# Performance work log

Measured on AMD Instinct MI355X. Metric: run time of the kernel, lower is better.

## Reference

```python
import math
import jax
import jax.numpy as jnp
from jax import lax

D_MODEL = 2048
BATCH = 1
SEQ = 8192
DEPTH = 4

GRID_W = 64
CTX_LEN = 256
DA_HEADS = 8
DA_HEAD_DIM = 64
DA_WIDTH = DA_HEADS * 2 * DA_HEAD_DIM
GQ_HEADS = 8
GQ_KV_HEADS = 2
GQ_GROUP = GQ_HEADS // GQ_KV_HEADS
GQ_HEAD_DIM = 128
GQ_WIDTH = GQ_HEADS * GQ_HEAD_DIM
GQ_KV_WIDTH = GQ_KV_HEADS * GQ_HEAD_DIM
S5_WIDTH = 1024
S5_GROUP = 16
S5_GROUPS = S5_WIDTH // S5_GROUP
S5_STATE = 64
S5_MAX_REAL = -1e-4
FFN_HIDDEN = -(-8 * D_MODEL // 768) * 256
N_BRANCH = 3
IN_SPLITS = (DA_WIDTH, 2 * DA_WIDTH, 3 * DA_WIDTH, 3 * DA_WIDTH + GQ_WIDTH, 3 * DA_WIDTH + GQ_WIDTH + GQ_KV_WIDTH, 3 * DA_WIDTH + GQ_WIDTH + 2 * GQ_KV_WIDTH, 3 * DA_WIDTH + GQ_WIDTH + 2 * GQ_KV_WIDTH + S5_WIDTH)
IN_WIDTH = 3 * DA_WIDTH + GQ_WIDTH + 2 * GQ_KV_WIDTH + S5_WIDTH + N_BRANCH * D_MODEL
Q_BLOCK = 128
ROPE_THETA = 10000.0
DEEPNORM_ALPHA = (2 * DEPTH) ** 0.25
DEEPNORM_BETA = (8 * DEPTH) ** -0.25
LN_EPS = 1e-6
RMS_EPS = 1e-6
DA_SUBLN_EPS = 1e-5


def layer_norm(x, g, b):
    xf = x.astype(jnp.float32)
    mu = jnp.mean(xf, axis=-1, keepdims=True)
    var = jnp.mean(jnp.square(xf - mu), axis=-1, keepdims=True)
    y = (xf - mu) * lax.rsqrt(var + LN_EPS)
    return (y * g.astype(jnp.float32) + b.astype(jnp.float32)).astype(x.dtype)


def rms_norm(x, w, eps):
    xf = x.astype(jnp.float32)
    y = xf * lax.rsqrt(jnp.mean(jnp.square(xf), axis=-1, keepdims=True) + eps)
    return (y * w.astype(jnp.float32)).astype(x.dtype)


def axial_rope_tables(rows, dim):
    row = jnp.broadcast_to(jnp.arange(rows, dtype=jnp.float32)[:, None], (rows, GRID_W)).reshape(-1)
    col = jnp.broadcast_to(jnp.arange(GRID_W, dtype=jnp.float32)[None, :], (rows, GRID_W)).reshape(-1)
    axis_dim = dim // 2
    inv_freq = ROPE_THETA ** (-jnp.arange(0, axis_dim, 2, dtype=jnp.float32) / axis_dim)
    ang_r = row[:, None] * inv_freq[None, :]
    ang_c = col[:, None] * inv_freq[None, :]
    ang = jnp.concatenate([ang_r, ang_r, ang_c, ang_c], axis=-1)
    return jnp.cos(ang), jnp.sin(ang)


def apply_axial_rope(z, cos, sin):
    quarter = z.shape[-1] // 4
    z4 = z.reshape(z.shape[:-1] + (2, 2, quarter))
    rot = jnp.stack([-z4[..., 1, :], z4[..., 0, :]], axis=-2).reshape(z.shape)
    cos_b = cos[None, :, None, :]
    sin_b = sin[None, :, None, :]
    return (z.astype(jnp.float32) * cos_b + rot.astype(jnp.float32) * sin_b).astype(z.dtype)


def sweep_query_blocks(fn, qs):
    n = qs[0].shape[-2]
    nb = n // Q_BLOCK
    blocks = tuple(jnp.moveaxis(q.reshape(q.shape[:-2] + (nb, Q_BLOCK, q.shape[-1])), -3, 0) for q in qs)
    out = lax.map(fn, blocks)
    out = jnp.moveaxis(out, 0, -3)
    return out.reshape(out.shape[:-3] + (n, out.shape[-1]))


def diff_attn_core(q1, q2, k1, k2, v, lam):
    scale = DA_HEAD_DIM ** -0.5
    s1 = jnp.einsum('bhqd,bhsd->bhqs', q1, k1).astype(jnp.float32) * scale
    s2 = jnp.einsum('bhqd,bhsd->bhqs', q2, k2).astype(jnp.float32) * scale
    p = jax.nn.softmax(s1, axis=-1) - lam * jax.nn.softmax(s2, axis=-1)
    return jnp.einsum('bhqs,bhsd->bhqd', p.astype(v.dtype), v)


def gqa_core(q, k, v):
    s = jnp.einsum('bkgqd,bksd->bkgqs', q, k).astype(jnp.float32) * (GQ_HEAD_DIM ** -0.5)
    p = jax.nn.softmax(s, axis=-1)
    return jnp.einsum('bkgqs,bksd->bkgqd', p.astype(v.dtype), v)


def s5_discretize(a_re, a_im, log_dt, b_re, b_im):
    a_re = jnp.minimum(a_re, S5_MAX_REAL)
    dt = jnp.exp(log_dt)[:, None]
    mag = jnp.exp(a_re * dt)
    lr = mag * jnp.cos(a_im * dt)
    li = mag * jnp.sin(a_im * dt)
    den = jnp.square(a_re) + jnp.square(a_im)
    nr = lr - 1.0
    cr = (nr * a_re + li * a_im) / den
    ci = (li * a_re - nr * a_im) / den
    bbr = cr[..., None] * b_re - ci[..., None] * b_im
    bbi = cr[..., None] * b_im + ci[..., None] * b_re
    return lr, li, bbr, bbi


def complex_scan_op(e1, e2):
    a1r, a1i, b1r, b1i = e1
    a2r, a2i, b2r, b2i = e2
    return (a1r * a2r - a1i * a2i, a1r * a2i + a1i * a2r,
            a2r * b1r - a2i * b1i + b2r, a2r * b1i + a2i * b1r + b2i)


def s5_scan(u, lr, li, bbr, bbi, s0, reverse):
    br = jnp.einsum('blgh,gph->blgp', u, bbr)
    bi = jnp.einsum('blgh,gph->blgp', u, bbi)
    if s0 is not None:
        s0r, s0i = s0
        idx = u.shape[1] - 1 if reverse else 0
        br = br.at[:, idx].add(lr * s0r - li * s0i)
        bi = bi.at[:, idx].add(lr * s0i + li * s0r)
    ar = jnp.broadcast_to(lr, br.shape)
    ai = jnp.broadcast_to(li, bi.shape)
    _, _, xr, xi = lax.associative_scan(complex_scan_op, (ar, ai, br, bi), reverse=reverse, axis=1)
    return xr, xi


def s5_readout(xr, xi, c_re, c_im):
    return jnp.einsum('blgp,ghp->blgh', xr, c_re) - jnp.einsum('blgp,ghp->blgh', xi, c_im)


def s5_mixer(u, uc, p, need_ctx_out):
    b, n, _ = u.shape
    n_ctx = uc.shape[1]
    uf = u.astype(jnp.float32).reshape(b, n, S5_GROUPS, S5_GROUP)
    ucf = uc.astype(jnp.float32).reshape(b, n_ctx, S5_GROUPS, S5_GROUP)
    d_skip = p['s5_d'].astype(jnp.float32).reshape(S5_GROUPS, S5_GROUP)
    y = uf * d_skip
    yc = ucf * d_skip
    for direction in range(2):
        reverse = direction == 1
        lr, li, bbr, bbi = s5_discretize(p['s5_a_re'][direction].astype(jnp.float32), p['s5_a_im'][direction].astype(jnp.float32), p['s5_log_dt'][direction].astype(jnp.float32), p['s5_b_re'][direction].astype(jnp.float32), p['s5_b_im'][direction].astype(jnp.float32))
        c_re = p['s5_c_re'][direction].astype(jnp.float32)
        c_im = p['s5_c_im'][direction].astype(jnp.float32)
        cxr, cxi = s5_scan(ucf, lr, li, bbr, bbi, None, reverse)
        last = 0 if reverse else n_ctx - 1
        xr, xi = s5_scan(uf, lr, li, bbr, bbi, (cxr[:, last], cxi[:, last]), reverse)
        y = y + s5_readout(xr, xi, c_re, c_im)
        if need_ctx_out:
            yc = yc + s5_readout(cxr, cxi, c_re, c_im)
    y = y.reshape(b, n, S5_WIDTH).astype(u.dtype)
    yc = yc.reshape(b, n_ctx, S5_WIDTH).astype(uc.dtype) if need_ctx_out else None
    return y, yc


def s5_glu(y, p):
    a, g = jnp.split(jax.nn.gelu(y) @ p['w_glu'], 2, axis=-1)
    return a * jax.nn.sigmoid(g)


def swiglu(h, p):
    return (jax.nn.silu(h @ p['w_ffn_gate']) * (h @ p['w_ffn_up'])) @ p['w_ffn_down']


def token_mixer(h, hc, p, lam_init, rope, need_ctx_out):
    b, n, _ = h.shape
    n_ctx = hc.shape[1]
    cos_da, sin_da, cos_gq, sin_gq = rope
    qa, ka, va, qb, kb, vb, u, gt = jnp.split(h @ p['w_in'], IN_SPLITS, axis=-1)
    qac, kac, vac, qbc, kbc, vbc, uc, gtc = jnp.split(hc @ p['w_in'], IN_SPLITS, axis=-1)

    def heads_first(z, n_heads):
        return z.reshape(b, z.shape[1], n_heads, -1).transpose(0, 2, 1, 3)

    def da_qk(z, cos=None, sin=None):
        m = z.shape[1]
        z = z.reshape(b, m, 2 * DA_HEADS, DA_HEAD_DIM)
        if cos is not None:
            z = apply_axial_rope(z, cos, sin)
        z = z.reshape(b, m, DA_HEADS, 2, DA_HEAD_DIM).transpose(0, 3, 2, 1, 4)
        return z[:, 0], z[:, 1]

    q1, q2 = da_qk(qa, cos_da, sin_da)
    k1, k2 = da_qk(ka, cos_da, sin_da)
    q1c, q2c = da_qk(qac)
    k1c, k2c = da_qk(kac)
    v_a = heads_first(va, DA_HEADS)
    v_ac = heads_first(vac, DA_HEADS)
    k1_all = jnp.concatenate([k1, k1c], axis=2)
    k2_all = jnp.concatenate([k2, k2c], axis=2)
    va_all = jnp.concatenate([v_a, v_ac], axis=2)
    lam = (jnp.exp(jnp.sum(p['da_lam_q1'].astype(jnp.float32) * p['da_lam_k1'].astype(jnp.float32)))
           - jnp.exp(jnp.sum(p['da_lam_q2'].astype(jnp.float32) * p['da_lam_k2'].astype(jnp.float32))) + lam_init)

    def da_out(o):
        m = o.shape[2]
        o = rms_norm(o.transpose(0, 2, 1, 3), p['da_subln_w'], DA_SUBLN_EPS) * (1.0 - lam_init)
        return o.reshape(b, m, DA_WIDTH) @ p['w_pa']

    o_a = sweep_query_blocks(lambda qs: diff_attn_core(qs[0], qs[1], k1_all, k2_all, va_all, lam), (q1, q2))
    pa = da_out(o_a)

    def gq_heads(z, n_heads, norm_w, cos=None, sin=None):
        m = z.shape[1]
        z = rms_norm(z.reshape(b, m, n_heads, GQ_HEAD_DIM), norm_w, RMS_EPS)
        if cos is not None:
            z = apply_axial_rope(z, cos, sin)
        return z.transpose(0, 2, 1, 3)

    qg = gq_heads(qb, GQ_HEADS, p['gq_qnorm_w'], cos_gq, sin_gq).reshape(b, GQ_KV_HEADS, GQ_GROUP, n, GQ_HEAD_DIM)
    kg = gq_heads(kb, GQ_KV_HEADS, p['gq_knorm_w'], cos_gq, sin_gq)
    kgc = gq_heads(kbc, GQ_KV_HEADS, p['gq_knorm_w'])
    kg_all = jnp.concatenate([kg, kgc], axis=2)
    vg_c = heads_first(vbc, GQ_KV_HEADS)
    vg_all = jnp.concatenate([heads_first(vb, GQ_KV_HEADS), vg_c], axis=2)

    def gq_out(o):
        m = o.shape[3]
        return o.reshape(b, GQ_HEADS, m, GQ_HEAD_DIM).transpose(0, 2, 1, 3).reshape(b, m, GQ_WIDTH) @ p['w_pb']

    o_b = sweep_query_blocks(lambda qs: gqa_core(qs[0], kg_all, vg_all), (qg,))
    pb = gq_out(o_b)

    y_s5, yc_s5 = s5_mixer(u, uc, p, need_ctx_out)
    pc = s5_glu(y_s5, p)

    g = jax.nn.sigmoid(gt.reshape(b, n, N_BRANCH, D_MODEL))
    out = (g[:, :, 0] * pa + g[:, :, 1] * pb + g[:, :, 2] * pc) @ p['w_o']
    if not need_ctx_out:
        return out, None
    qgc = gq_heads(qbc, GQ_HEADS, p['gq_qnorm_w']).reshape(b, GQ_KV_HEADS, GQ_GROUP, n_ctx, GQ_HEAD_DIM)
# ... rest of the reference not shown
```

## Files before the change

### kernel.hip

```cpp
#include <hip/hip_runtime.h>
#include <cstdio>
#include <cstdint>

#define LAS __attribute__((address_space(3)))
#define GAS __attribute__((address_space(1)))
typedef unsigned short bf16_t;
typedef short bf16x8 __attribute__((ext_vector_type(8)));
typedef short s16x4 __attribute__((ext_vector_type(4)));
typedef float f32x4 __attribute__((ext_vector_type(4)));
typedef float f32x2 __attribute__((ext_vector_type(2)));
typedef float f32x16 __attribute__((ext_vector_type(16)));
typedef unsigned u32x4 __attribute__((ext_vector_type(4)));
typedef unsigned u32x2 __attribute__((ext_vector_type(2)));

constexpr int NT = 8448, NLAT = 8192, NCTX = 256, DM = 2048, NIN = 11776, FF = 5632, NL = 4;
constexpr int C_QA = 0, C_KA = 1024, C_VA = 2048, C_QB = 3072, C_KB = 4096, C_VB = 4352, C_U = 4608, C_G = 5632;
constexpr float DN_ALPHA = 1.6817928305074290f;
constexpr int NWAVES = 8, NTHR = 512;
constexpr int MOD_SLABS = 32;

constexpr size_t al256(size_t x) { return (x + 255) & ~(size_t)255; }
constexpr size_t WS_CTL = 0, CTL_ZERO_BYTES = 1u << 20;
constexpr size_t WS_MODP = CTL_ZERO_BYTES;
constexpr size_t WS_MOD = WS_MODP + al256((size_t)MOD_SLABS * NL * 2 * 12288 * 4);
constexpr size_t WS_LAMV = WS_MOD + al256((size_t)NL * 2 * 12288 * 4);
constexpr size_t WS_ROPE_DA = WS_LAMV + 256;
constexpr size_t WS_ROPE_GQ = WS_ROPE_DA + 128 * 16 * 8;
constexpr size_t WS_LAM = WS_ROPE_GQ + 128 * 32 * 8;
constexpr size_t WS_BB = WS_LAM + (size_t)NL * 2 * 64 * 64 * 16;
constexpr size_t WS_CC = WS_BB + (size_t)NL * 2 * 64 * 128 * 16 * 2;
constexpr size_t WS_F = WS_CC + (size_t)NL * 64 * 16 * 256 * 2;
constexpr size_t WS_W = al256(WS_F + (size_t)2 * 66 * 64 * 64 * 8);
__host__ __device__ constexpr bool win_tile_fp8(int pt) { return !((pt >= 8 && pt < 12) || (pt >= 18 && pt < 22)); }
__host__ __device__ constexpr int win_tile_slot(int pt) { return pt < 8 ? pt : pt < 12 ? pt - 8 : pt < 18 ? pt - 4 : pt < 22 ? pt - 14 : pt - 8; }
__host__ __device__ constexpr int win_fp8_tile(int j) { return j < 8 ? j : j < 14 ? j + 4 : j + 8; }
__host__ __device__ constexpr int win_bf16_tile(int j) { return j < 4 ? j + 8 : j + 14; }
constexpr size_t W_IN = 0;
constexpr size_t W_PAB = W_IN + (size_t)2048 * DM * 2;
constexpr size_t W_GLU = W_PAB + (size_t)4096 * 1024 * 2;
constexpr size_t W_O = W_GLU + (size_t)4096 * 1024 * 2;
constexpr size_t W_GU = W_O + (size_t)DM * DM * 2;
constexpr size_t W_DN = W_GU + (size_t)2 * FF * DM * 2;
constexpr size_t W_IN8 = W_DN + (size_t)DM * FF * 2;
constexpr size_t W_LAYER = W_IN8 + (size_t)9728 * DM;
constexpr size_t WS_XRES = al256(WS_W + NL * W_LAYER);
constexpr size_t WS_H = WS_XRES + (size_t)NT * DM * 4;
constexpr size_t WS_Z = WS_H + (size_t)NT * DM * 2;
constexpr size_t WS_ODA = WS_Z + (size_t)NT * NIN * 2;
constexpr size_t WS_APB = WS_ODA + (size_t)NT * DM * 2;
constexpr size_t WS_AGLU = WS_APB + (size_t)2 * NT * 1024 * 2;
constexpr size_t WS_PG = WS_AGLU + (size_t)NT * 1024 * 2;
constexpr size_t WS_MRG = WS_PG + (size_t)2 * NT * DM * 2;
constexpr size_t WS_T = WS_MRG + (size_t)NT * DM * 2;
constexpr size_t WS_ACT = WS_T + (size_t)NT * DM * 4;
constexpr size_t WS_SLAB = WS_ACT + (size_t)NT * FF * 2;
constexpr int SPLIT_O = 16, SPLIT_D = 22;
constexpr size_t WS_POW = WS_SLAB + (size_t)SPLIT_D * NCTX * DM * 4;
constexpr size_t WS_BBF = WS_POW + (size_t)NL * 2 * 64 * 17 * 64 * 8;
constexpr size_t WS_KTAB = WS_BBF + (size_t)NL * 2 * 64 * 64 * 16 * 8;
constexpr size_t WS_ETAB = WS_KTAB + (size_t)NL * 64 * 2 * 16 * 256 * 4;
constexpr size_t WS_BTAB = WS_ETAB + (size_t)NL * 64 * 256 * 256 * 2;
constexpr size_t WS_AP = WS_BTAB + (size_t)NL * 64 * 256 * 512 * 2;
constexpr size_t WS_S = WS_AP + (size_t)64 * 768 * 512 * 2;
constexpr size_t WS_H8 = WS_S + (size_t)64 * 768 * 256 * 4;
constexpr size_t WS_QB8 = WS_H8 + (size_t)NT * DM;
constexpr size_t WS_KB8 = WS_QB8 + (size_t)NT * 1024;
constexpr size_t WS_QKA8 = WS_KB8 + (size_t)NT * 256;
constexpr size_t WS_VB8T = WS_QKA8 + (size_t)NT * 2048;
constexpr size_t WS_VA8T = WS_VB8T + (size_t)2 * 132 * 128 * 64;
constexpr size_t WS_STATS = WS_VA8T + (size_t)8 * 132 * 128 * 64;
constexpr size_t WS_IDAFF = WS_STATS + (size_t)NLAT * 8;
constexpr size_t WS_END = WS_IDAFF + (size_t)2 * DM * 4;

constexpr int CW_TMO = 0, CW_BAR = 4096;

__device__ __forceinline__ unsigned f2bf(float f) { unsigned u = __builtin_bit_cast(unsigned, f); return (u + 0x7fffu + ((u >> 16) & 1u)) >> 16; }
__device__ __forceinline__ unsigned pk2(float lo, float hi) { return f2bf(lo) | (f2bf(hi) << 16); }
typedef float f32x2_ __attribute__((ext_vector_type(2))); typedef __bf16 bf16x2_ __attribute__((ext_vector_type(2)));
__device__ __forceinline__ unsigned cvt_pk_bf16(float lo, float hi) { const f32x2_ v = {lo, hi}; return __builtin_bit_cast(unsigned, __builtin_convertvector(v, bf16x2_)); }
__device__ __forceinline__ float bflo(unsigned w) { return __builtin_bit_cast(float, w << 16); }
__device__ __forceinline__ float bfhi(unsigned w) { return __builtin_bit_cast(float, w & 0xffff0000u); }
__device__ __forceinline__ void unpack8(u32x4 w, float (&f)[8]) { f[0] = bflo(w.x); f[1] = bfhi(w.x); f[2] = bflo(w.y); f[3] = bfhi(w.y); f[4] = bflo(w.z); f[5] = bfhi(w.z); f[6] = bflo(w.w); f[7] = bfhi(w.w); }
__device__ __forceinline__ u32x4 pack8(const float (&f)[8]) { u32x4 w; w.x = cvt_pk_bf16(f[0], f[1]); w.y = cvt_pk_bf16(f[2], f[3]); w.z = cvt_pk_bf16(f[4], f[5]); w.w = cvt_pk_bf16(f[6], f[7]); return w; }
__device__ __forceinline__ unsigned pk4_fp8(float a, float b, float c, float d) { int w = __builtin_amdgcn_cvt_pk_fp8_f32(a, b, 0, false); w = __builtin_amdgcn_cvt_pk_fp8_f32(c, d, w, true); return (unsigned)w; }
__device__ __forceinline__ float sigmoidf_(float x) { return __builtin_amdgcn_rcpf(1.f + __builtin_amdgcn_exp2f(-1.4426950408889634f * x)); }
__device__ __forceinline__ float siluf_(float x) { return x * sigmoidf_(x); }
__device__ __forceinline__ float gelu_tanh(float x) { const float z = 0.7978845608028654f * (x + 0.044715f * x * x * x); return x * sigmoidf_(2.f * z); }
__device__ __forceinline__ float wave_sum(float v) {
#pragma unroll
    for (int o = 1; o < 64; o <<= 1) v += __shfl_xor(v, o);
    return v;
}
__device__ __forceinline__ int opaque_tid() { int t = threadIdx.x; asm volatile("" : "+v"(t)); return t; }
#define LDS_WAIT() asm volatile("s_waitcnt lgkmcnt(0)" ::: "memory")
#define VM_WAIT() asm volatile("s_waitcnt vmcnt(0)" ::: "memory")

__device__ __forceinline__ void dsincos(double x, double& s, double& c) {
    const double inv2pi = 0.15915494309189533577, twopi = 6.283185307179586476925;
    double r = x * inv2pi; r = r - __builtin_rint(r); r *= twopi;
    double sg = 1.0;
    if (r > 1.5707963267948966) { r = 3.141592653589793 - r; sg = -1.0; } else if (r < -1.5707963267948966) { r = -3.141592653589793 - r; sg = -1.0; }
    const double r2 = r * r;
    double ss = 1.0, cc = 1.0, ts = 1.0, tc = 1.0;
#pragma unroll
    for (int k = 1; k <= 12; ++k) { tc *= -r2 / (double)((2 * k - 1) * (2 * k)); ts *= -r2 / (double)((2 * k) * (2 * k + 1)); cc += tc; ss += ts; }
    s = ss * r; c = sg * cc;
}
__device__ __forceinline__ double dexp(double x) {
    const double n = __builtin_rint(x * 1.4426950408889634);
    const double r = x - n * 0.6931471805599453094;
    double t = 1.0, sum = 1.0;
#pragma unroll
    for (int k = 1; k <= 14; ++k) { t *= r / (double)k; sum += t; }
    return __builtin_ldexp(sum, (int)n);
}

namespace pg8 {
constexpr int BM = 256, BK = 64, HALF = 128, HTB = HALF * BK * 2, STAGE_BYTES = 8 * HTB, NXCD = 8, WGM = 8;
__host__ __device__ __forceinline__ int lds_byte(int r, int c) { const int st = (r >> 4) * 2 + (c >> 5), rr = r & 15, cc = c & 31, ob = rr * 64 + cc * 2; return st * 1024 + (ob ^ (((ob >> 9) & 1) << 5)); }
__host__ __device__ __forceinline__ void stage_rc(int b, int& R, int& C) { const int st = b / 1024, sb = b % 1024, swz = sb ^ (((sb >> 9) & 1) << 5); R = (st >> 1) * 16 + swz / 64; C = (st & 1) * 32 + (swz % 64) / 2; }
__host__ __device__ __forceinline__ int perm32(int rho) { const int n = rho >> 4, i = rho & 15; return 8 * (i >> 2) + 4 * n + (i & 3); }
struct Unit { int pm, pn, kt0, nt; };
struct Gemm { const bf16_t* A; const bf16_t* Bt; int M, N, K, lda, ldb; };
struct StaticOrder {
    int nM, nN, nwg, G, c;
    __host__ __device__ void init(int M, int N, int G_, int c_) { nM = M / BM; nN = N / BM; nwg = nM * nN; G = G_; c = c_; }
    __host__ __device__ bool next(int i, Unit& u) const { const long L = (long)i * G + c; if (L >= nwg) return false; unit((int)L, u); return true; }
    __host__ __device__ void unit(int L, Unit& u) const {
        int wgid = L; { const int q = nwg / NXCD, r = nwg % NXCD, xcd = wgid % NXCD, off = wgid / NXCD; wgid = (xcd < r ? xcd * (q + 1) : r * (q + 1) + (xcd - r) * q) + off; }
        const int nig = WGM * nN, gid = wgid / nig, fm = gid * WGM, gsz = (nM - fm) < WGM ? (nM - fm) : WGM;
        u.pm = fm + ((wgid % nig) % gsz); u.pn = (wgid % nig) / gsz; u.kt0 = 0; u.nt = 0;
    }
    __device__ __forceinline__ void a_ready(const Unit&) const {}
    __device__ __forceinline__ void done(const Unit&) const {}
};
struct WinOrder {
    StaticOrder b;
    __host__ __device__ void init(int M, int N, int G_, int c_) { b.init(M, N, G_, c_); }
    __host__ __device__ bool next(int i, Unit& u) const {
        if (b.G != 256) return b.next(i, u);
        const int c = b.c; int L;
        if (i < 3) L = i * 256 + c;
        else if (i == 3) { if (c >= 240 && c < 248) return false; L = 768 + c; }
        else if (i == 4) { if (c < 230) L = 1024 + c; else if (c < 238) L = 768 + c + 10; else return false; }
        else return false;
        b.unit(L, u); return true;
    }
    __device__ __forceinline__ void a_ready(const Unit&) const {}
    __device__ __forceinline__ void done(const Unit&) const {}
};
struct PairOrder {
    int nM, nwg, G, c;
    __host__ __device__ void init(int nM_, int G_, int c_) { nM = nM_; nwg = 2 * nM_ * 8; G = G_; c = c_; }
    __host__ __device__ bool next(int i, Unit& u) const {
        if (nM == 33 && G == 256) {
            if (i < 2) { const int L = i * 256 + c, which = L >> 8, r = L & 255; u.pm = 33 * which + (r & 31); u.pn = 8 * which + (r >> 5); u.kt0 = 0; u.nt = 0; return true; }
            if (i == 2 && c < 16) { const int which = c >> 3; u.pm = 33 * which + 32; u.pn = 8 * which + (c & 7); u.kt0 = 0; u.nt = 0; return true; }
            return false;
        }
        const long L = (long)i * G + c; if (L >= nwg) return false;
        const int per = nM * 8, which = (int)L / per, r = (int)L % per;
        u.pm = 33 * which + (r % nM); u.pn = 8 * which + (r / nM); u.kt0 = 0; u.nt = 0; return true;
    }
    __device__ __forceinline__ void a_ready(const Unit&) const {}
    __device__ __forceinline__ void done(const Unit&) const {}
};

struct ResSplitOrder {
    StaticOrder lat; int G, c, S, ntS; bool ctx;
    __host__ __device__ void init(int N, int G_, int c_, bool ctx_, int S_, int ntS_) { lat.init(8192, N, G_, c_); G = G_; c = c_; ctx = ctx_; S = S_; ntS = ntS_; }
    __host__ __device__ bool next(int i, Unit& u) const {
        const long L = (long)i * G + c;
        if (L < lat.nwg) return lat.next(i, u);
        const int j = (int)(L - lat.nwg); if (!ctx || j >= 8 * S) return false;
        u.pm = 32; u.pn = j & 7; u.kt0 = (j >> 3) * ntS; u.nt = ntS; return true;
    }
    __device__ __forceinline__ void a_ready(const Unit&) const {}
    __device__ __forceinline__ void done(const Unit&) const {}
};
struct S5Order {
    int nmt, G, c;
    __host__ __device__ void init(int nmt_, int G_, int c_) { nmt = nmt_; G = G_; c = c_; }
    __host__ __device__ bool next(int i, Unit& u) const {
        const long L = (long)i * G + c; if (c < 0 || L >= 64 * nmt) return false;
        const int g = (int)L / nmt, mt = (int)L % nmt; u.pm = 3 * g + mt; u.pn = g; u.kt0 = 0; u.nt = 0; return true;
    }
    __device__ __forceinline__ void a_ready(const Unit&) const {}
    __device__ __forceinline__ void done(const Unit&) const {}
};
template <class Epi, class Sched, bool ALIGN_EPI = false, bool SP2 = false, bool FP8 = false>
__device__ __forceinline__ void gemm_phase(LAS unsigned char* lds, const Gemm g, const Sched& S, const Epi& E) {
    const int tid = opaque_tid(), wid = __builtin_amdgcn_readfirstlane(tid >> 6), lane = tid & 63, wr = wid >> 2, wc = wid & 3, fr = lane & 15, fq = lane >> 4;
    const int K = g.K, nt = K / BK, lda = g.lda ? g.lda : K, ldb = g.ldb ? g.ldb : K;
    unsigned voffA[2], voffB[2];
#pragma unroll
    for (int i = 0; i < 2; ++i) { int R, C; stage_rc(tid * 16 + i * 8192, R, C); const int Rb = Epi::PERM ? ((R & ~31) + perm32(R & 31)) : R;
        voffA[i] = (unsigned)(R * lda + C) * 2u; voffB[i] = (unsigned)(Rb * ldb + C) * 2u; }
    const size_t kstep = (size_t)(BK * 2);
    const size_t hstepA = (size_t)HALF * lda * 2, hstepB = (size_t)HALF * ldb * 2;
    const size_t tstepA = 2 * hstepA, tstepB = 2 * hstepB;
    const unsigned ldsw = (unsigned)wid * 1024u;
    const int aoff = lds_byte(wr * 64 + fr, fq * 8), boff = lds_byte(wc * 32 + fr, fq * 8);
#define PG8_SA(b, h) (((b) * 2 + (h)) * HTB)
#define PG8_SB(b, h) ((4 + (b) * 2 + (h)) * HTB)
#define PG8_STAGE(bufoff, gbase, voff) do { _Pragma("unroll") for (int _i = 0; _i < 2; ++_i) \
        __builtin_amdgcn_global_load_lds((const unsigned*)((const char*)(gbase) + (voff)[_i]), (LAS unsigned*)(lds + (bufoff) + ldsw + _i * 8192), 16, 0, 0); } while (0)
    typedef int v8i_ __attribute__((ext_vector_type(8))); typedef int v4i_ __attribute__((ext_vector_type(4)));
#define PG8_LDA(dst, b, h) do { _Pragma("unroll") for (int m = 0; m < 4; ++m) { const v4i_ lo_ = *(const LAS v4i_*)(lds + PG8_SA(b, h) + aoff + m * 2048), hi_ = *(const LAS v4i_*)(lds + PG8_SA(b, h) + aoff + m * 2048 + 1024); \
        dst[m] = __builtin_shufflevector(lo_, hi_, 0, 1, 2, 3, 4, 5, 6, 7); } } while (0)
#define PG8_LDB(dst, b, h) do { _Pragma("unroll") for (int n = 0; n < 2; ++n) { const v4i_ lo_ = *(const LAS v4i_*)(lds + PG8_SB(b, h) + boff + n * 2048), hi_ = *(const LAS v4i_*)(lds + PG8_SB(b, h) + boff + n * 2048 + 1024); \
        dst[n] = __builtin_shufflevector(lo_, hi_, 0, 1, 2, 3, 4, 5, 6, 7); } } while (0)
#define PG8_HALF(v, k) __builtin_bit_cast(bf16x8, (k) == 0 ? __builtin_shufflevector(v, v, 0, 1, 2, 3) : __builtin_shufflevector(v, v, 4, 5, 6, 7))
#define PG8_MMA(ai, bj, At, Bt) do { __builtin_amdgcn_s_setprio(1); _Pragma("unroll") for (int m = 0; m < 4; ++m) _Pragma("unroll") for (int n = 0; n < 2; ++n) { \
        if constexpr (FP8) asm volatile("v_mfma_scale_f32_16x16x128_f8f6f4 %0, %1, %2, %0, %3, %3 op_sel_hi:[0,0,0]" : "+v"(acc[ai][bj][m][n]) : "v"(Bt[n]), "v"(At[m]), "v"(one_scale));   \
        else { acc[ai][bj][m][n] = __builtin_amdgcn_mfma_f32_16x16x32_bf16(PG8_HALF(Bt[n], 0), PG8_HALF(At[m], 0), acc[ai][bj][m][n], 0, 0, 0); \
               acc[ai][bj][m][n] = __builtin_amdgcn_mfma_f32_16x16x32_bf16(PG8_HALF(Bt[n], 1), PG8_HALF(At[m], 1), acc[ai][bj][m][n], 0, 0, 0); } } \
        __builtin_amdgcn_s_setprio(0); } while (0)
#define PG8_WAIT_V(n) asm volatile("s_waitcnt vmcnt(" #n ")" ::: "memory")
#define PG8_WAIT_L(n) asm volatile("s_waitcnt lgkmcnt(" #n ")" ::: "memory")
#define PG8_BAR __builtin_amdgcn_s_barrier()
#define PG8_SCHED __builtin_amdgcn_sched_barrier(0)
    Unit cur, nxt; int ui = 0;
    if (!S.next(0, cur)) return;
    f32x4 acc[2][2][4][2];
#pragma unroll
    for (int a = 0; a < 2; ++a)
#pragma unroll
        for (int b = 0; b < 2; ++b)
#pragma unroll
            for (int m = 0; m < 4; ++m)
#pragma unroll
                for (int n = 0; n < 2; ++n) acc[a][b][m][n] = (f32x4){0.f, 0.f, 0.f, 0.f};
    v8i_ At[4], B0[2], B1[2]; const int one_scale = 0x7f7f7f7f; (void)one_scale;
    const char* cA = (const char*)g.A + (size_t)cur.pm * tstepA + (size_t)cur.kt0 * kstep; const char* cB = (const char*)g.Bt + (size_t)cur.pn * tstepB + (size_t)cur.kt0 * kstep;
    S.a_ready(cur);
    if constexpr (SP2) {
        PG8_STAGE(PG8_SB(0, 0), cB, voffB); PG8_STAGE(PG8_SB(0, 1), cB + hstepB, voffB); PG8_STAGE(PG8_SA(0, 0), cA, voffA); PG8_STAGE(PG8_SA(0, 1), cA + hstepA, voffA);
        if (wr == 1) PG8_BAR;
        PG8_WAIT_V(2); PG8_BAR;
        PG8_STAGE(PG8_SB(1, 0), cB + kstep, voffB); PG8_STAGE(PG8_SA(1, 0), cA + kstep, voffA); PG8_STAGE(PG8_SB(1, 1), cB + hstepB + kstep, voffB);
        PG8_WAIT_V(6); PG8_BAR;
    } else {
        PG8_STAGE(PG8_SB(0, 0), cB, voffB); PG8_STAGE(PG8_SA(0, 0), cA, voffA); PG8_STAGE(PG8_SB(0, 1), cB + hstepB, voffB); PG8_STAGE(PG8_SA(0, 1), cA + hstepA, voffA);
        if (wr == 1) PG8_BAR;
        PG8_WAIT_V(4); PG8_BAR;
        PG8_STAGE(PG8_SB(1, 0), cB + kstep, voffB); PG8_STAGE(PG8_SA(1, 0), cA + kstep, voffA); PG8_STAGE(PG8_SB(1, 1), cB + hstepB + kstep, voffB);
        PG8_WAIT_V(6); PG8_BAR;
    }
    for (;;) {
        const bool has_next = S.next(ui + 1, nxt);
        const char* nA = has_next ? (const char*)g.A + (size_t)nxt.pm * tstepA + (size_t)nxt.kt0 * kstep : cA; const char* nB = has_next ? (const char*)g.Bt + (size_t)nxt.pn * tstepB + (size_t)nxt.kt0 * kstep : cB;
        const int ntu = cur.nt ? cur.nt : nt;
        for (int t = 0; t < ntu; t += 2) {
            const bool last = (t == ntu - 2);
            const char* a1 = cA + (size_t)(t + 1) * kstep;
            const char* a2 = last ? nA : cA + (size_t)(t + 2) * kstep; const char* b2 = last ? nB : cB + (size_t)(t + 2) * kstep;
            const char* a3 = a2 + kstep; const char* b3 = b2 + kstep;
            if (last && has_next) S.a_ready(nxt);
            if constexpr (SP2) {
            PG8_LDB(B0, 0, 0); PG8_LDB(B1, 0, 1); PG8_SCHED; PG8_LDA(At, 0, 0); PG8_STAGE(PG8_SA(1, 1), a1 + hstepA, voffA);
            PG8_WAIT_V(8); PG8_WAIT_L(0); PG8_BAR; PG8_MMA(0, 0, At, B0); PG8_MMA(0, 1, At, B1); PG8_BAR; PG8_SCHED;
            PG8_LDA(At, 0, 1); PG8_STAGE(PG8_SB(0, 0), b2, voffB); PG8_STAGE(PG8_SB(0, 1), b2 + hstepB, voffB); PG8_STAGE(PG8_SA(0, 0), a2, voffA);
            PG8_WAIT_V(8); PG8_WAIT_L(0); PG8_BAR; PG8_MMA(1, 0, At, B0); PG8_MMA(1, 1, At, B1); PG8_BAR; PG8_SCHED;
            PG8_LDB(B0, 1, 0); PG8_LDB(B1, 1, 1); PG8_SCHED; PG8_LDA(At, 1, 0); PG8_STAGE(PG8_SA(0, 1), a2 + hstepA, voffA);
            PG8_WAIT_V(8); PG8_WAIT_L(0); PG8_BAR; PG8_MMA(0, 0, At, B0); PG8_MMA(0, 1, At, B1); PG8_BAR; PG8_SCHED;
            PG8_LDA(At, 1, 1); PG8_STAGE(PG8_SB(1, 0), b3, voffB); PG8_STAGE(PG8_SB(1, 1), b3 + hstepB, voffB); PG8_STAGE(PG8_SA(1, 0), a3, voffA);
            PG8_WAIT_V(8); PG8_WAIT_L(0); PG8_BAR; PG8_MMA(1, 0, At, B0); PG8_MMA(1, 1, At, B1); PG8_BAR; PG8_SCHED;
            } else {
            PG8_LDB(B0, 0, 0); PG8_SCHED; PG8_LDA(At, 0, 0); PG8_STAGE(PG8_SA(1, 1), a1 + hstepA, voffA);
            PG8_WAIT_L(8); PG8_BAR; PG8_WAIT_L(0); PG8_MMA(0, 0, At, B0); PG8_BAR; PG8_SCHED;
// ... 906 lines not shown
    for (int it = F.gw * 64 + F.lane; it < NL * 2 * 12288; it += F.NGW * 64) { const int j = it % 12288, ls = it / 12288, l = ls >> 1;
        float s = F.in[I_BADA][l * 12288 + j]; const float* P = (const float*)(F.ws + WS_MODP) + (size_t)ls * 12288 + j;
        for (int sl = 0; sl < MOD_SLABS; ++sl) s += P[(size_t)sl * NL * 2 * 12288];
        ((float*)(F.ws + WS_MOD))[it] = s; }
#pragma nounroll
    for (int pass_ = 0; pass_ < 2; ++pass_) {
        if ((pass_ == 0) == ((F.wave & 1) != 0)) {
            for (int it = F.gw * 64 + F.lane; it < NL * 64 * 2 * 256; it += F.NGW * 64) s5_ktab_item(F, it);
            for (int it = F.gw * 64 + F.lane; it < NL * 64 * 256 * 32; it += 4 * F.NGW * 64) { s5_etab_items<4>(F, it, F.NGW * 64, NL * 64 * 256 * 32); s5_gtab_items<4>(F, it, F.NGW * 64, NL * 64 * 256 * 32); }
        } else {
            for (int it = F.gw; it < NL * IT_LAYER; it += F.NGW) convert_item(F, it, wscr);
        }
    }
    GRID_BAR();
    for (int c = F.gw * 64 + F.lane; c < 2 * DM; c += F.NGW * 64) ((float*)(F.ws + WS_IDAFF))[c] = c < DM ? 1.f : 0.f;
#pragma nounroll
    for (int pass_ = 0; pass_ < 2; ++pass_) {
        if ((pass_ == 0) == ((F.wave & 1) != 0)) {
            for (int it = F.gw * 64 + F.lane; it < NL * 64 * 256 * 32; it += 4 * F.NGW * 64) s5_ttab_items<4>(F, it, F.NGW * 64, NL * 64 * 256 * 32);
        } else {
        for (int t = F.gw; t < NT; t += F.NGW) { const bool lat = t < NLAT; const float* md = (const float*)(F.ws + WS_MOD) + (lat ? 0 : 12288);
            const float* xr = lat ? F.in[I_X] + (size_t)t * DM : F.in[I_CTX] + (size_t)(t - NLAT) * DM;
            modulate_row(F.lane, xr, (lat ? (float*)(F.ws + WS_T) : (float*)(F.ws + WS_XRES)) + (size_t)t * DM, (bf16_t*)(F.ws + WS_H) + (size_t)t * DM, (unsigned char*)(F.ws + WS_H8) + (size_t)t * DM, md, md + DM);
            if (lat && F.lane == 0) { f32x2 st = {0.f, 1.f}; *(f32x2*)((float*)(F.ws + WS_STATS) + 2 * t) = st; } }
        }
    }
    GRID_BAR();

    for (int l = 0; l < NL; ++l) {
        GAS unsigned char* wl = F.ws + WS_W + (size_t)l * W_LAYER;
        const bool last = (l == NL - 1);
        const int Mrows = last ? NLAT : NT;
        const float* modl = (const float*)(F.ws + WS_MOD) + (size_t)l * 2 * 12288;
        { int k8_ = DM / 2; asm volatile("" : "+s"(k8_));
          pg8::Gemm g{(const bf16_t*)(F.ws + WS_H8), (const bf16_t*)(wl + W_IN8), NT, 9728, k8_, DM / 2, DM / 2}; pg8::WinOrder S; S.init(NT, 9728, F.G, (int)blockIdx.x);
          pg8::EpiIn E{(bf16_t*)(F.ws + WS_Z), (bf16_t*)(F.ws + WS_AP), 1, 1.f / 64.f};
          pg8::gemm_phase<pg8::EpiIn, pg8::WinOrder, true, true, true>(F.lds, g, S, E); }
        { pg8::Gemm g{(const bf16_t*)(F.ws + WS_H), (const bf16_t*)(wl + W_IN), NT, 2048, DM}; pg8::StaticOrder S; S.init(NT, 2048, F.G, ((int)blockIdx.x + 16) % F.G);
          pg8::EpiIn E{(bf16_t*)(F.ws + WS_Z), (bf16_t*)(F.ws + WS_AP), 0, 1.f};
          pg8::gemm_phase<pg8::EpiIn, pg8::StaticOrder, true, true, false>(F.lds, g, S, E); }
        GRID_BAR();
        for (int t = F.gw; t < NT; t += F.NGW) prep_row(F, l, t);
        for (int t = F.gw; t < 10 * 132 * 4; t += F.NGW) vt8_task(F, t, F.lds + F.wave * 16384);
        { __syncthreads(); int ks_ = 256; asm volatile("" : "+s"(ks_));
          pg8::Gemm g{(const bf16_t*)(F.ws + WS_AP), (const bf16_t*)(F.ws + WS_ETAB) + (size_t)l * 64 * 256 * 256, 64 * 768, 64 * 256, ks_, 512, 256}; pg8::S5Order S; S.init(3, F.G, (int)blockIdx.x);
          pg8::EpiS E{(float*)(F.ws + WS_S)};
          pg8::gemm_phase<pg8::EpiS, pg8::S5Order, true, true>(F.lds, g, S, E); }
        GRID_BAR();
        for (int t = F.gw; t < 128 * 33; t += F.NGW) s5_scan_task<1>(F, l, t);
        {
            const bf16_t* Z = (const bf16_t*)(F.ws + WS_Z);
#define GQ_UNIT(FAST_) att::attn_dense_body<true, FAST_>((const bf16_t*)((const unsigned char*)(F.ws + WS_QB8) + qrow * 1024 + h * 128), (const bf16_t*)((const unsigned char*)(F.ws + WS_KB8) + krow * 256 + (h >> 2) * 128), \
                (const bf16_t*)((const unsigned char*)(F.ws + WS_VB8T) + ((size_t)(h >> 2) * 132 + (krow >> 6)) * 8192), (bf16_t*)(F.ws + WS_APB) + ((size_t)NT + qrow) * 1024 + h * 128, 1024, seq, 0, 1.f, 8.f, (char*)lds_raw)
#define DA_UNIT(FAST_) att::attn_dense_body<false, FAST_>((const bf16_t*)((const unsigned char*)(F.ws + WS_QKA8) + qrow * 2048 + hs * 64), (const bf16_t*)((const unsigned char*)(F.ws + WS_QKA8) + krow * 2048 + 1024 + hs * 64), \
                (const bf16_t*)((const unsigned char*)(F.ws + WS_VA8T) + ((size_t)(hs >> 1) * 132 + (krow >> 6)) * 8192), (bf16_t*)(F.ws + WS_ODA) + qrow * DM + hs * 128, DM, seq, 0, 1.f, 8.f, (char*)lds_raw)
            unsigned redo = 0u, bit = 1u;
            for (int u = (int)blockIdx.x; u < 256 + (last ? 0 : 24); u += F.G, bit <<= 1) { if (u >= 256 && u < 272) continue;
                const bool cx = u >= 256; const int h = cx ? u - 272 : u >> 5, seq = cx ? NCTX : NT; const size_t qrow = cx ? (size_t)NLAT : (size_t)(u & 31) * 256, krow = cx ? (size_t)NLAT : 0;
                if (GQ_UNIT(true)) redo |= bit;
                __syncthreads();
            }
            bit = 1u << 8;
            for (int u = (int)blockIdx.x; u < 512 + (last ? 0 : 16); u += F.G, bit <<= 1) {
                const bool cx = u >= 512; const int hs = cx ? u - 512 : u >> 5, seq = cx ? NCTX : NT; const size_t qrow = cx ? (size_t)NLAT : (size_t)(u & 31) * 256, krow = cx ? (size_t)NLAT : 0;
                if (DA_UNIT(true)) redo |= bit;
                __syncthreads();
            }
            if (redo & 0xffu) { bit = 1u;
                for (int u = (int)blockIdx.x; u < 256 + (last ? 0 : 24); u += F.G, bit <<= 1) { if (!(redo & bit)) continue;
                    const bool cx = u >= 256; const int h = cx ? u - 272 : u >> 5, seq = cx ? NCTX : NT; const size_t qrow = cx ? (size_t)NLAT : (size_t)(u & 31) * 256, krow = cx ? (size_t)NLAT : 0;
                    GQ_UNIT(false); __syncthreads(); } }
            if (redo >> 8) { bit = 1u << 8;
                for (int u = (int)blockIdx.x; u < 512 + (last ? 0 : 16); u += F.G, bit <<= 1) { if (!(redo & bit)) continue;
                    const bool cx = u >= 512; const int hs = cx ? u - 512 : u >> 5, seq = cx ? NCTX : NT; const size_t qrow = cx ? (size_t)NLAT : (size_t)(u & 31) * 256, krow = cx ? (size_t)NLAT : 0;
                    DA_UNIT(false); __syncthreads(); } }
#undef GQ_UNIT
#undef DA_UNIT
        }
        GRID_BAR();
        { const float lam = ((const float*)(F.ws + WS_LAMV))[l]; const float lam_init = 0.8f - 0.6f * __expf(-0.3f * (float)l);
          for (int t = F.gw; t < 128 * 33; t += F.NGW) s5_scan_task<2>(F, l, t);
          for (int t = F.gw; t < Mrows; t += F.NGW) da_combine_row(F, l, t, lam, 1.f - lam_init); }
        GRID_BAR();
        { pg8::Gemm g{(const bf16_t*)(F.ws + WS_APB), (const bf16_t*)(wl + W_PAB), 2 * NT, 4096, 1024}; pg8::PairOrder S; S.init(Mrows / 256, F.G, (int)blockIdx.x);
          pg8::EpiGate E{(const bf16_t*)(F.ws + WS_Z), (bf16_t*)(F.ws + WS_PG)};
          pg8::gemm_phase<pg8::EpiGate, pg8::PairOrder, true, true>(F.lds, g, S, E); }
        {
          int ky_ = 512; asm volatile("" : "+s"(ky_));
          pg8::Gemm g{(const bf16_t*)(F.ws + WS_AP), (const bf16_t*)(F.ws + WS_BTAB) + (size_t)l * 64 * 256 * 512, 64 * 768, 64 * 256, ky_, 512, 512}; pg8::S5Order S;
          S.init(last ? 2 : 3, F.G, (!last && F.G == 256) ? (int)blockIdx.x - 16 : (int)blockIdx.x);
          pg8::EpiY E{(bf16_t*)(F.ws + WS_AGLU), last ? 512 : 528};
          pg8::gemm_phase<pg8::EpiY, pg8::S5Order, true, true>(F.lds, g, S, E); }
        GRID_BAR();
        { pg8::Gemm g{(const bf16_t*)(F.ws + WS_AGLU), (const bf16_t*)(wl + W_GLU), Mrows, 4096, 1024}; pg8::StaticOrder S; S.init(Mrows, 4096, F.G, (int)blockIdx.x);
          pg8::EpiGlu E{(const bf16_t*)(F.ws + WS_Z), (const bf16_t*)(F.ws + WS_PG), (bf16_t*)(F.ws + WS_MRG)};
          pg8::gemm_phase<pg8::EpiGlu, pg8::StaticOrder, true, true>(F.lds, g, S, E); }
        GRID_BAR();
        { pg8::Gemm g{(const bf16_t*)(F.ws + WS_MRG), (const bf16_t*)(wl + W_O), Mrows, DM, DM}; pg8::ResSplitOrder S; S.init(DM, F.G, (int)blockIdx.x, !last, SPLIT_O, (DM / 64) / SPLIT_O);
          const float* pg_ = l == 0 ? (const float*)(F.ws + WS_IDAFF) : F.in[I_LNFG] + (l - 1) * DM; const float* pb_ = l == 0 ? (const float*)(F.ws + WS_IDAFF) + DM : F.in[I_LNFB] + (l - 1) * DM;
          pg8::EpiRes E{(const float*)(F.ws + WS_STATS), pg_, pb_, (float*)(F.ws + WS_T), modl + 2 * DM, modl + 12288 + 2 * DM, (float*)(F.ws + WS_SLAB)};
          pg8::gemm_phase<pg8::EpiRes, pg8::ResSplitOrder, true, true>(F.lds, g, S, E); }
        GRID_BAR();
        {
        for (int t = F.gw; t < NLAT; t += F.NGW)
            ln_row(F.lane, (const float*)(F.ws + WS_T) + (size_t)t * DM, (float*)nullptr, (bf16_t*)(F.ws + WS_H) + (size_t)t * DM,
                   F.in[I_LNMG] + l * DM, F.in[I_LNMB] + l * DM, modl + 3 * DM, modl + 4 * DM, (unsigned char*)nullptr, (float*)(F.ws + WS_STATS) + 2 * t);
        if (!last) for (int r = (int)blockIdx.x; r < NCTX; r += F.G) { const float* md = modl + 12288;
            ln_ctx_row(F, r, (const float*)(F.ws + WS_SLAB), SPLIT_O, md + 2 * DM, F.in[I_LNMG] + l * DM, F.in[I_LNMB] + l * DM, md + 3 * DM, md + 4 * DM, false); }
        }
        GRID_BAR();
        { pg8::Gemm g{(const bf16_t*)(F.ws + WS_H), (const bf16_t*)(wl + W_GU), Mrows, 2 * FF, DM}; pg8::StaticOrder S; S.init(Mrows, 2 * FF, F.G, (int)blockIdx.x);
          pg8::EpiSwi E{(bf16_t*)(F.ws + WS_ACT)};
          pg8::gemm_phase<pg8::EpiSwi, pg8::StaticOrder, true, true>(F.lds, g, S, E); }
        GRID_BAR();
        { pg8::Gemm g{(const bf16_t*)(F.ws + WS_ACT), (const bf16_t*)(wl + W_DN), Mrows, DM, FF}; pg8::ResSplitOrder S; S.init(DM, F.G, (int)blockIdx.x, !last, SPLIT_D, (FF / 64) / SPLIT_D);
          pg8::EpiRes E{(const float*)(F.ws + WS_STATS), F.in[I_LNMG] + l * DM, F.in[I_LNMB] + l * DM, (float*)(F.ws + WS_T), modl + 5 * DM, modl + 12288 + 5 * DM, (float*)(F.ws + WS_SLAB)};
          pg8::gemm_phase<pg8::EpiRes, pg8::ResSplitOrder, true, true>(F.lds, g, S, E); }
        GRID_BAR();
        {
        for (int t = F.gw; t < NLAT; t += F.NGW) { const float* mdn = modl + 2 * 12288;
            float* dst = last ? (float*)(F.out + (size_t)t * DM) : (float*)nullptr;
            ln_row(F.lane, (const float*)(F.ws + WS_T) + (size_t)t * DM, dst, last ? (bf16_t*)nullptr : (bf16_t*)(F.ws + WS_H) + (size_t)t * DM,
                   F.in[I_LNFG] + l * DM, F.in[I_LNFB] + l * DM, mdn, mdn + DM, last ? (unsigned char*)nullptr : (unsigned char*)(F.ws + WS_H8) + (size_t)t * DM, (float*)(F.ws + WS_STATS) + 2 * t); }
        if (!last) for (int r = (int)blockIdx.x; r < NCTX; r += F.G) { const float* mdn = modl + 3 * 12288;
            ln_ctx_row(F, r, (const float*)(F.ws + WS_SLAB), SPLIT_D, modl + 12288 + 5 * DM, F.in[I_LNFG] + l * DM, F.in[I_LNFB] + l * DM, mdn, mdn + DM, true); }
        }
        if (!last) GRID_BAR();
    }
}

extern "C" void kernel_launch(void* const* d_in, const int* in_sizes, int n_in, void* d_out, int out_size, void* d_ws, size_t ws_size, hipStream_t stream) {
    static int grid = 0;
    if (grid == 0) {
        if (n_in != 33 || out_size != NLAT * DM || ws_size < WS_END) { fprintf(stderr, "kernel_launch: built for 33 inputs, out %d, ws >= %zu; got n_in %d out %d ws %zu\n", NLAT * DM, (size_t)WS_END, n_in, out_size, ws_size); grid = -1; return; }
        int dev = 0, cus = 0;
        if (hipGetDevice(&dev) != hipSuccess || hipDeviceGetAttribute(&cus, hipDeviceAttributeMultiprocessorCount, dev) != hipSuccess) { grid = -1; return; }
        if (hipFuncSetAttribute((const void*)hyb_fwd, hipFuncAttributeMaxDynamicSharedMemorySize, LDS_BYTES) != hipSuccess) { fprintf(stderr, "kernel_launch: hipFuncSetAttribute failed\n"); grid = -1; return; }
        int per_cu = 0;
        if (hipOccupancyMaxActiveBlocksPerMultiprocessor(&per_cu, (const void*)hyb_fwd, NTHR, LDS_BYTES) != hipSuccess || per_cu < 1) { fprintf(stderr, "kernel_launch: occupancy query says %d\n", per_cu); }
        (void)hipGetLastError();
        grid = cus;
    }
    if (grid < 0) return;
    (void)hipMemsetAsync((char*)d_ws + WS_CTL, 0, CTL_ZERO_BYTES, stream);
    Args a{};
    for (int i = 0; i < 33; ++i) a.in[i] = (const float*)d_in[i];
    a.out = (float*)d_out; a.ws = (unsigned char*)d_ws;
    hipLaunchKernelGGL(hyb_fwd, dim3(grid), dim3(NTHR), LDS_BYTES, stream, a);
}
```

Measured before the change: 7.126 ms.

## Overlap context GLU GEMM with S5 and gate GEMMs via counter-based dataflow

The S5 output GEMM now runs before the branch-pair gate GEMM, and the pair schedule puts the context-row tiles first. Per-unit atomic counters signal when context-row tiles of both producers finish. Sixteen workgroups then compute the context-row GLU tiles inside the same phase, waiting on those counters instead of a grid barrier, so the following GLU phase only covers latent rows. This shortens the GLU phase and fills idle workgroups in the earlier phase, at the cost of spin-wait synchronisation, extra release fences, and a bounded spin timeout that could break correctness if it expires.

```diff
diff --git a/kernel.hip b/kernel.hip
--- a/kernel.hip
+++ b/kernel.hip
@@ -72,7 +72,7 @@
 constexpr size_t WS_IDAFF = WS_STATS + (size_t)NLAT * 8;
 constexpr size_t WS_END = WS_IDAFF + (size_t)2 * DM * 4;
 
-constexpr int CW_TMO = 0, CW_BAR = 4096;
+constexpr int CW_TMO = 0, CW_BAR = 4096, CW_FLOW = 16384;
 
 __device__ __forceinline__ unsigned f2bf(float f) { unsigned u = __builtin_bit_cast(unsigned, f); return (u + 0x7fffu + ((u >> 16) & 1u)) >> 16; }
 __device__ __forceinline__ unsigned pk2(float lo, float hi) { return f2bf(lo) | (f2bf(hi) << 16); }
@@ -122,6 +122,15 @@
 __host__ __device__ __forceinline__ int perm32(int rho) { const int n = rho >> 4, i = rho & 15; return 8 * (i >> 2) + 4 * n + (i & 3); }
 struct Unit { int pm, pn, kt0, nt; };
 struct Gemm { const bf16_t* A; const bf16_t* Bt; int M, N, K, lda, ldb; };
+__device__ __forceinline__ void unit_signal(unsigned* cnt) {
+    asm volatile("s_waitcnt vmcnt(0)" ::: "memory"); __builtin_amdgcn_s_barrier();
+    if (threadIdx.x == 0) { __builtin_amdgcn_fence(__ATOMIC_RELEASE, "agent"); asm volatile("s_waitcnt vmcnt(0)" ::: "memory"); (void)__hip_atomic_fetch_add(cnt, 1u, __ATOMIC_RELAXED, __HIP_MEMORY_SCOPE_AGENT); }
+}
+__device__ __forceinline__ void unit_wait(unsigned* cnt, unsigned target) {
+    if (threadIdx.x == 0) { unsigned sp = 0u; while (__hip_atomic_load(cnt, __ATOMIC_RELAXED, __HIP_MEMORY_SCOPE_AGENT) < target) { __builtin_amdgcn_s_sleep(1); if (++sp > (1u << 22)) break; }
+        __builtin_amdgcn_fence(__ATOMIC_ACQUIRE, "agent"); asm volatile("s_waitcnt vmcnt(0)" ::: "memory"); }
+    __builtin_amdgcn_s_barrier();
+}
 struct StaticOrder {
     int nM, nN, nwg, G, c;
     __host__ __device__ void init(int M, int N, int G_, int c_) { nM = M / BM; nN = N / BM; nwg = nM * nN; G = G_; c = c_; }
@@ -150,12 +159,13 @@
     __device__ __forceinline__ void done(const Unit&) const {}
 };
 struct PairOrder {
-    int nM, nwg, G, c;
-    __host__ __device__ void init(int nM_, int G_, int c_) { nM = nM_; nwg = 2 * nM_ * 8; G = G_; c = c_; }
+    int nM, nwg, G, c; unsigned* sig;
+    __host__ __device__ void init(int nM_, int G_, int c_, unsigned* sig_ = nullptr) { nM = nM_; nwg = 2 * nM_ * 8; G = G_; c = c_; sig = sig_; }
     __host__ __device__ bool next(int i, Unit& u) const {
         if (nM == 33 && G == 256) {
-            if (i < 2) { const int L = i * 256 + c, which = L >> 8, r = L & 255; u.pm = 33 * which + (r & 31); u.pn = 8 * which + (r >> 5); u.kt0 = 0; u.nt = 0; return true; }
-            if (i == 2 && c < 16) { const int which = c >> 3; u.pm = 33 * which + 32; u.pn = 8 * which + (c & 7); u.kt0 = 0; u.nt = 0; return true; }
+            const int j = c < 16 ? i - 1 : i;
+            if (j < 0) { const int which = c >> 3; u.pm = 33 * which + 32; u.pn = 8 * which + (c & 7); u.kt0 = 0; u.nt = 0; return true; }
+            if (j < 2) { const int L = j * 256 + c, which = L >> 8, r = L & 255; u.pm = 33 * which + (r & 31); u.pn = 8 * which + (r >> 5); u.kt0 = 0; u.nt = 0; return true; }
             return false;
         }
         const long L = (long)i * G + c; if (L >= nwg) return false;
@@ -163,7 +173,7 @@
         u.pm = 33 * which + (r % nM); u.pn = 8 * which + (r / nM); u.kt0 = 0; u.nt = 0; return true;
     }
     __device__ __forceinline__ void a_ready(const Unit&) const {}
-    __device__ __forceinline__ void done(const Unit&) const {}
+    __device__ __forceinline__ void done(const Unit& u) const { if (sig && (u.pm == 32 || u.pm == 65)) unit_signal(sig); }
 };
 
 struct ResSplitOrder {
@@ -179,13 +189,20 @@
     __device__ __forceinline__ void done(const Unit&) const {}
 };
 struct S5Order {
-    int nmt, G, c;
-    __host__ __device__ void init(int nmt_, int G_, int c_) { nmt = nmt_; G = G_; c = c_; }
+    int nmt, G, c; unsigned* sig;
+    __host__ __device__ void init(int nmt_, int G_, int c_, unsigned* sig_ = nullptr) { nmt = nmt_; G = G_; c = c_; sig = sig_; }
     __host__ __device__ bool next(int i, Unit& u) const {
         const long L = (long)i * G + c; if (c < 0 || L >= 64 * nmt) return false;
         const int g = (int)L / nmt, mt = (int)L % nmt; u.pm = 3 * g + mt; u.pn = g; u.kt0 = 0; u.nt = 0; return true;
     }
     __device__ __forceinline__ void a_ready(const Unit&) const {}
+    __device__ __forceinline__ void done(const Unit& u) const { if (sig && u.pm - 3 * u.pn == 2) unit_signal(sig); }
+};
+struct CtxGluOrder {
+    int c; unsigned* w1; unsigned* w2;
+    __host__ __device__ void init(int c_, unsigned* w1_, unsigned* w2_) { c = c_; w1 = w1_; w2 = w2_; }
+    __host__ __device__ bool next(int i, Unit& u) const { if (i != 0 || c < 0 || c >= 16) return false; u.pm = 32; u.pn = c; u.kt0 = 0; u.nt = 0; return true; }
+    __device__ __forceinline__ void a_ready(const Unit&) const { unit_wait(w1, 16u); unit_wait(w2, 64u); }
     __device__ __forceinline__ void done(const Unit&) const {}
 };
 template <class Epi, class Sched, bool ALIGN_EPI = false, bool SP2 = false, bool FP8 = false>
@@ -1258,17 +1275,22 @@
           for (int t = F.gw; t < 128 * 33; t += F.NGW) s5_scan_task<2>(F, l, t);
           for (int t = F.gw; t < Mrows; t += F.NGW) da_combine_row(F, l, t, lam, 1.f - lam_init); }
         GRID_BAR();
-        { pg8::Gemm g{(const bf16_t*)(F.ws + WS_APB), (const bf16_t*)(wl + W_PAB), 2 * NT, 4096, 1024}; pg8::PairOrder S; S.init(Mrows / 256, F.G, (int)blockIdx.x);
-          pg8::EpiGate E{(const bf16_t*)(F.ws + WS_Z), (bf16_t*)(F.ws + WS_PG)};
-          pg8::gemm_phase<pg8::EpiGate, pg8::PairOrder, true, true>(F.lds, g, S, E); }
-        {
-          int ky_ = 512; asm volatile("" : "+s"(ky_));
-          pg8::Gemm g{(const bf16_t*)(F.ws + WS_AP), (const bf16_t*)(F.ws + WS_BTAB) + (size_t)l * 64 * 256 * 512, 64 * 768, 64 * 256, ky_, 512, 512}; pg8::S5Order S;
-          S.init(last ? 2 : 3, F.G, (!last && F.G == 256) ? (int)blockIdx.x - 16 : (int)blockIdx.x);
-          pg8::EpiY E{(bf16_t*)(F.ws + WS_AGLU), last ? 512 : 528};
-          pg8::gemm_phase<pg8::EpiY, pg8::S5Order, true, true>(F.lds, g, S, E); }
+        { const bool dflow = !last && F.G == 256; unsigned* c1_ = ctl + CW_FLOW + 128 * l; unsigned* c2_ = c1_ + 64;
+          { int ky_ = 512; asm volatile("" : "+s"(ky_));
+            pg8::Gemm g{(const bf16_t*)(F.ws + WS_AP), (const bf16_t*)(F.ws + WS_BTAB) + (size_t)l * 64 * 256 * 512, 64 * 768, 64 * 256, ky_, 512, 512}; pg8::S5Order S;
+            S.init(last ? 2 : 3, F.G, dflow ? (int)blockIdx.x - 16 : (int)blockIdx.x, dflow ? c2_ : (unsigned*)nullptr);
+            pg8::EpiY E{(bf16_t*)(F.ws + WS_AGLU), last ? 512 : 528};
+            pg8::gemm_phase<pg8::EpiY, pg8::S5Order, true, true>(F.lds, g, S, E); }
+          { pg8::Gemm g{(const bf16_t*)(F.ws + WS_APB), (const bf16_t*)(wl + W_PAB), 2 * NT, 4096, 1024}; pg8::PairOrder S; S.init(Mrows / 256, F.G, (int)blockIdx.x, dflow ? c1_ : (unsigned*)nullptr);
+            pg8::EpiGate E{(const bf16_t*)(F.ws + WS_Z), (bf16_t*)(F.ws + WS_PG)};
+            pg8::gemm_phase<pg8::EpiGate, pg8::PairOrder, true, true>(F.lds, g, S, E); }
+          if (dflow) { pg8::Gemm g{(const bf16_t*)(F.ws + WS_AGLU), (const bf16_t*)(wl + W_GLU), NT, 4096, 1024}; pg8::CtxGluOrder S; S.init((int)blockIdx.x - 208, c1_, c2_);
+            pg8::EpiGlu E{(const bf16_t*)(F.ws + WS_Z), (const bf16_t*)(F.ws + WS_PG), (bf16_t*)(F.ws + WS_MRG)};
+            pg8::gemm_phase<pg8::EpiGlu, pg8::CtxGluOrder, true, true>(F.lds, g, S, E); }
+        }
         GRID_BAR();
-        { pg8::Gemm g{(const bf16_t*)(F.ws + WS_AGLU), (const bf16_t*)(wl + W_GLU), Mrows, 4096, 1024}; pg8::StaticOrder S; S.init(Mrows, 4096, F.G, (int)blockIdx.x);
+        { const int Mg = (!last && F.G == 256) ? NLAT : Mrows;
+          pg8::Gemm g{(const bf16_t*)(F.ws + WS_AGLU), (const bf16_t*)(wl + W_GLU), Mg, 4096, 1024}; pg8::StaticOrder S; S.init(Mg, 4096, F.G, (int)blockIdx.x);
           pg8::EpiGlu E{(const bf16_t*)(F.ws + WS_Z), (const bf16_t*)(F.ws + WS_PG), (bf16_t*)(F.ws + WS_MRG)};
           pg8::gemm_phase<pg8::EpiGlu, pg8::StaticOrder, true, true>(F.lds, g, S, E); }
         GRID_BAR();
```

Result: no change. 7.069 ms (-0.8%).
